# Kernel optimization log

Hardware: AMD Instinct MI355X
Metric: run time of the kernel (lower is better)

Reference implementation:

```python
import jax, jax.numpy as jnp
from jax import lax
import numpy as np


D_MODEL = 1024
BATCH = 32
SEQ = 2048
DEPTH = 2

HEAD_DIM = D_MODEL // 16
MIX_WIDTH = D_MODEL // 2
FOX_HEADS = MIX_WIDTH // HEAD_DIM
SWA_Q_HEADS = MIX_WIDTH // HEAD_DIM
SWA_KV_HEADS = 2
SWA_WINDOW = 128
MLSTM_HEADS = 4
MLSTM_HEAD_DIM = MIX_WIDTH // MLSTM_HEADS
CONV_WIDTH = 4
D_FF = 4 * D_MODEL
N_BRANCHES = 3
BLOCK = 128
ROPE_THETA = 10000.0
EPS = 1e-6

IN_SPLITS = (
    MIX_WIDTH, MIX_WIDTH, MIX_WIDTH, FOX_HEADS,
    SWA_Q_HEADS * HEAD_DIM, SWA_KV_HEADS * HEAD_DIM, SWA_KV_HEADS * HEAD_DIM,
    MIX_WIDTH, MIX_WIDTH, MIX_WIDTH, MLSTM_HEADS, MLSTM_HEADS, MIX_WIDTH,
    N_BRANCHES * D_MODEL,
)
IN_WIDTH = sum(IN_SPLITS)


def _rmsnorm(x, g):
    xf = x.astype(jnp.float32)
    y = xf * lax.rsqrt(jnp.mean(xf * xf, axis=-1, keepdims=True) + EPS)
    return (y * g.astype(jnp.float32)).astype(x.dtype)


def _rope_tables(seq, dim):
    inv = ROPE_THETA ** (-jnp.arange(0, dim, 2, dtype=jnp.float32) / dim)
    ang = jnp.arange(seq, dtype=jnp.float32)[:, None] * inv[None, :]
    return jnp.cos(ang), jnp.sin(ang)


def _rope(x, cos, sin):
    xf = x.astype(jnp.float32)
    x1, x2 = jnp.split(xf, 2, axis=-1)
    c = cos[None, :, None, :]
    s = sin[None, :, None, :]
    return jnp.concatenate([x1 * c - x2 * s, x1 * s + x2 * c], axis=-1).astype(x.dtype)


def _fox_attention(q, k, v, f_logit):
    B, S, H, Dh = q.shape
    nb = S // BLOCK
    scale = Dh ** -0.5
    c = jnp.cumsum(jax.nn.log_sigmoid(f_logit.astype(jnp.float32)), axis=1).transpose(0, 2, 1)
    qb = q.reshape(B, nb, BLOCK, H, Dh).transpose(1, 0, 2, 3, 4)
    cb = c.reshape(B, H, nb, BLOCK).transpose(2, 0, 1, 3)
    k_pos = jnp.arange(S)

    def one_block(args):
        i, qi, ci = args
        logits = jnp.einsum('bqhd,bshd->bhqs', qi, k, preferred_element_type=jnp.float32) * scale
        logits = logits + ci[..., :, None] - c[:, :, None, :]
        q_pos = i * BLOCK + jnp.arange(BLOCK)
        mask = k_pos[None, :] <= q_pos[:, None]
        p = jax.nn.softmax(jnp.where(mask, logits, -jnp.inf), axis=-1)
        return jnp.einsum('bhqs,bshd->bqhd', p.astype(v.dtype), v)

    out = lax.map(one_block, (jnp.arange(nb), qb, cb))
    return out.transpose(1, 0, 2, 3, 4).reshape(B, S, H * Dh)


def _swa_sink_attention(q, k, v, sinks):
    B, S, Hq, Dh = q.shape
    Hkv = k.shape[2]
    G = Hq // Hkv
    nb = S // BLOCK
    scale = Dh ** -0.5
    qb = q.reshape(B, nb, BLOCK, Hkv, G, Dh)

    def frame(t):
        tb = t.reshape(B, nb, BLOCK, Hkv, Dh)
        prev = jnp.pad(tb, ((0, 0), (1, 0), (0, 0), (0, 0), (0, 0)))[:, :-1]
        return jnp.concatenate([prev, tb], axis=2)

    kf, vf = frame(k), frame(v)
    logits = jnp.einsum('bnqhgd,bnkhd->bnhgqk', qb, kf, preferred_element_type=jnp.float32) * scale
    q_pos = jnp.arange(nb)[:, None, None] * BLOCK + jnp.arange(BLOCK)[None, :, None]
    k_pos = jnp.arange(nb)[:, None, None] * BLOCK - BLOCK + jnp.arange(2 * BLOCK)[None, None, :]
    mask = (k_pos <= q_pos) & (k_pos > q_pos - SWA_WINDOW) & (k_pos >= 0)
    logits = jnp.where(mask[None, :, None, None], logits, -jnp.inf)
    sink = jnp.broadcast_to(sinks.astype(jnp.float32).reshape(1, 1, Hkv, G, 1, 1), logits.shape[:-1] + (1,))
    p = jax.nn.softmax(jnp.concatenate([logits, sink], axis=-1), axis=-1)[..., :-1]
    out = jnp.einsum('bnhgqk,bnkhd->bnqhgd', p.astype(v.dtype), vf)
    return out.reshape(B, S, Hq * Dh)


def _causal_conv_silu(x, w, b):
    S = x.shape[1]
    W = w.shape[0]
    xp = jnp.pad(x, ((0, 0), (W - 1, 0), (0, 0)))
    y = b
    for j in range(W):
        y = y + xp[:, j:j + S] * w[j]
    return jax.nn.silu(y)


def _mlstm_chunkwise(q, k, v, i_logit, f_logit):
    B, S, H, Dh = q.shape
    L = BLOCK
    nc = S // L
    f32 = jnp.float32

    def chunks(t):
        return t.astype(f32).reshape(B, nc, L, H, -1).transpose(1, 0, 3, 2, 4)

    qc = chunks(q)
    kc = chunks(k) * (Dh ** -0.5)
    vc = chunks(v)
    ic = i_logit.astype(f32).reshape(B, nc, L, H).transpose(1, 0, 3, 2)
    bc = jnp.cumsum(jax.nn.log_sigmoid(f_logit.astype(f32)).reshape(B, nc, L, H).transpose(1, 0, 3, 2), axis=-1)
    causal = jnp.tril(jnp.ones((L, L), dtype=bool))

    def step(carry, xs):
        C, n, m = carry
        qi, ki, vi, ii, bi = xs
        a = bi + m[..., None]
        D = jnp.where(causal, bi[..., :, None] - bi[..., None, :] + ii[..., None, :], -jnp.inf)
        mt = jnp.maximum(a, jnp.max(D, axis=-1))
        w_inter = jnp.exp(a - mt)
        s = jnp.exp(D - mt[..., None]) * jnp.einsum('bhtd,bhsd->bhts', qi, ki)
        num = w_inter[..., None] * jnp.einsum('bhtd,bhde->bhte', qi, C) + jnp.einsum('bhts,bhse->bhte', s, vi)
        den = w_inter * jnp.einsum('bhtd,bhd->bht', qi, n) + jnp.sum(s, axis=-1)
        h = num / jnp.maximum(jnp.abs(den), jnp.exp(-mt))[..., None]
        bL = bi[..., -1]
        g = bL[..., None] - bi + ii
        m_new = jnp.maximum(bL + m, jnp.max(g, axis=-1))
        decay = jnp.exp(bL + m - m_new)
        wk = jnp.exp(g - m_new[..., None])
        C_new = decay[..., None, None] * C + jnp.einsum('bhs,bhsd,bhse->bhde', wk, ki, vi)
        n_new = decay[..., None] * n + jnp.einsum('bhs,bhsd->bhd', wk, ki)
        return (C_new, n_new, m_new), h

    init = (jnp.zeros((B, H, Dh, Dh), f32), jnp.zeros((B, H, Dh), f32), jnp.zeros((B, H), f32))
    _, hs = lax.scan(step, init, (qc, kc, vc, ic, bc))
    return hs.transpose(1, 0, 3, 2, 4).reshape(B, S, H, Dh)


def _hybrid_layer(x, cos, sin, norm_mix, w_in, fox_f_bias, fox_q_norm, fox_k_norm,
                  swa_q_norm, swa_k_norm, swa_sinks, conv_w, conv_b, mlstm_i_bias,
                  mlstm_f_bias, mlstm_out_norm, w_branch, w_out, norm_mlp, w_up, w_down):
    B, S, _ = x.shape
    h = _rmsnorm(x, norm_mix)
    u = jnp.einsum('bsd,de->bse', h, w_in)
    offsets = np.cumsum(IN_SPLITS)[:-1].tolist()
    fq, fk, fv, ff, sq, sk, sv, mq, mk, mv, mi, mf, mo, gl = jnp.split(u, offsets, axis=-1)

    def heads(t, n_heads):
        return t.reshape(B, S, n_heads, -1)

    y_fox = _fox_attention(_rmsnorm(heads(fq, FOX_HEADS), fox_q_norm),
                           _rmsnorm(heads(fk, FOX_HEADS), fox_k_norm),
                           heads(fv, FOX_HEADS), ff + fox_f_bias)
    sq = _rope(_rmsnorm(heads(sq, SWA_Q_HEADS), swa_q_norm), cos, sin)
    sk = _rope(_rmsnorm(heads(sk, SWA_KV_HEADS), swa_k_norm), cos, sin)
    y_swa = _swa_sink_attention(sq, sk, heads(sv, SWA_KV_HEADS), swa_sinks)
    qk = _causal_conv_silu(jnp.concatenate([mq, mk], axis=-1), conv_w, conv_b)
    mq, mk = jnp.split(qk, 2, axis=-1)
    hm = _mlstm_chunkwise(heads(mq, MLSTM_HEADS), heads(mk, MLSTM_HEADS), heads(mv, MLSTM_HEADS),
                          mi + mlstm_i_bias, mf + mlstm_f_bias)
    hm = _rmsnorm(hm, mlstm_out_norm.reshape(MLSTM_HEADS, MLSTM_HEAD_DIM)).reshape(B, S, MIX_WIDTH)
    y_mlstm = (hm * jax.nn.sigmoid(mo.astype(jnp.float32))).astype(x.dtype)

    gates = jax.nn.sigmoid(gl.reshape(B, S, N_BRANCHES, D_MODEL))
    merged = (gates[:, :, 0] * jnp.einsum('bsc,cd->bsd', y_fox, w_branch[0])
              + gates[:, :, 1] * jnp.einsum('bsc,cd->bsd', y_swa, w_branch[1])
              + gates[:, :, 2] * jnp.einsum('bsc,cd->bsd', y_mlstm, w_branch[2]))
    x = x + jnp.einsum('bsd,de->bse', merged, w_out)

    h2 = _rmsnorm(x, norm_mlp)
    act = jnp.square(jax.nn.relu(jnp.einsum('bsd,df->bsf', h2, w_up)))
    return x + jnp.einsum('bsf,fd->bsd', act, w_down)


def setup_inputs(seed: int = 0) -> dict:
    key = jax.random.key(seed)
    ks = jax.random.split(key, 20)
    f32 = jnp.float32
    nrm = lambda k, shape, s: jax.random.normal(k, shape, f32) * s
    gain = lambda k, shape: 1.0 + 0.05 * jax.random.normal(k, shape, f32)
    return {
        'x': nrm(ks[0], (BATCH, SEQ, D_MODEL), 1.0),
        'norm_mix': gain(ks[1], (DEPTH, D_MODEL)),
        'w_in': nrm(ks[2], (DEPTH, D_MODEL, IN_WIDTH), D_MODEL ** -0.5),
        'fox_f_bias': 3.0 + 0.5 * jax.random.normal(ks[3], (DEPTH, FOX_HEADS), f32),
        'fox_q_norm': gain(ks[4], (DEPTH, HEAD_DIM)),
        'fox_k_norm': gain(ks[5], (DEPTH, HEAD_DIM)),
        'swa_q_norm': gain(ks[6], (DEPTH, HEAD_DIM)),
        'swa_k_norm': gain(ks[7], (DEPTH, HEAD_DIM)),
        'swa_sinks': nrm(ks[8], (DEPTH, SWA_Q_HEADS), 0.5),
        'conv_w': nrm(ks[9], (DEPTH, CONV_WIDTH, 2 * MIX_WIDTH), CONV_WIDTH ** -0.5),
        'conv_b': nrm(ks[10], (DEPTH, 2 * MIX_WIDTH), 0.02),
        'mlstm_i_bias': nrm(ks[11], (DEPTH, MLSTM_HEADS), 0.1),
        'mlstm_f_bias': 3.0 + 0.5 * jax.random.normal(ks[12], (DEPTH, MLSTM_HEADS), f32),
        'mlstm_out_norm': gain(ks[13], (DEPTH, MIX_WIDTH)),
        'w_branch': nrm(ks[14], (DEPTH, N_BRANCHES, MIX_WIDTH, D_MODEL), MIX_WIDTH ** -0.5),
        'w_out': nrm(ks[15], (DEPTH, D_MODEL, D_MODEL), D_MODEL ** -0.5),
        'norm_mlp': gain(ks[16], (DEPTH, D_MODEL)),
        'w_up': nrm(ks[17], (DEPTH, D_MODEL, D_FF), D_MODEL ** -0.5),
        'w_down': nrm(ks[18], (DEPTH, D_FF, D_MODEL), D_FF ** -0.5),
    }


def reference(x, norm_mix, w_in, fox_f_bias, fox_q_norm, fox_k_norm, swa_q_norm, swa_k_norm,
              swa_sinks, conv_w, conv_b, mlstm_i_bias, mlstm_f_bias, mlstm_out_norm, w_branch,
              w_out, norm_mlp, w_up, w_down):
    S = x.shape[1]
    cos, sin = _rope_tables(S, HEAD_DIM)
    for l in range(DEPTH):
        x = _hybrid_layer(x, cos, sin, norm_mix[l], w_in[l], fox_f_bias[l], fox_q_norm[l],
                          fox_k_norm[l], swa_q_norm[l], swa_k_norm[l], swa_sinks[l], conv_w[l],
                          conv_b[l], mlstm_i_bias[l], mlstm_f_bias[l], mlstm_out_norm[l],
                          w_branch[l], w_out[l], norm_mlp[l], w_up[l], w_down[l])
    return x
```

## Files before the change

kernel.hip:

```cpp
#include <hip/hip_runtime.h>
#include <hip/hip_cooperative_groups.h>
#include <cstdio>
#include <cstdint>
#include <cmath>
namespace cg = cooperative_groups;
namespace pg8 {
#define PG8_LAS __attribute__((address_space(3)))
typedef unsigned short bf16_t;
typedef short bf16x8 __attribute__((ext_vector_type(8)));
typedef float f32x4 __attribute__((ext_vector_type(4)));
typedef unsigned u32x4 __attribute__((ext_vector_type(4)));
constexpr int BM = 256, BK = 64, HALF = 128, HTB = HALF * BK * 2  , STAGE_BYTES = 8 * HTB, NXCD = 8, WGM = 8;

__host__ __device__ __forceinline__ int lds_byte(int r, int c) { const int st = (r >> 4) * 2 + (c >> 5), rr = r & 15, cc = c & 31, ob = rr * 64 + cc * 2; return st * 1024 + (ob ^ (((ob >> 9) & 1) << 5)); }
__host__ __device__ __forceinline__ void stage_rc(int b, int& R, int& C) { const int st = b / 1024, sb = b % 1024, swz = sb ^ (((sb >> 9) & 1) << 5); R = (st >> 1) * 16 + swz / 64; C = (st & 1) * 32 + (swz % 64) / 2; }
__host__ __device__ __forceinline__ int perm32(int rho) { const int n = rho >> 4, i = rho & 15; return 8 * (i >> 2) + 4 * n + (i & 3); }

struct Unit { int pm, pn; };
struct Gemm { const bf16_t* A; const bf16_t* Bt; int M, N, K; };

struct StaticOrder {
    int nM, nN, nwg, G, c;
    __host__ __device__ void init(int M, int N, int G_, int c_) { nM = M / BM; nN = N / BM; nwg = nM * nN; G = G_; c = c_; }
    __host__ __device__ bool next(int i, Unit& u) const {
// ... 60 lines not shown
#pragma unroll
                        for (int e = 0; e < 4; ++e) { const float a = fmaxf(v0[e], 0.f), b = fmaxf(v1[e], 0.f); v0[e] = a * a; v1[e] = b * b; }
                        u32x4 w; w.x = pk2(v0[0], v0[1]); w.y = pk2(v0[2], v0[3]); w.z = pk2(v1[0], v1[1]); w.w = pk2(v1[2], v1[3]);
                        *(u32x4*)(out + (size_t)row * ldo + col) = w;
                    }
                }
            }
    }
};
struct EpiB {
    static constexpr bool PERM = false, AFTER_DRAIN = false;
    const float* resid; float* out; bf16_t* xb; float* rs;
    __device__ __forceinline__ void operator()(const f32x4 (&acc)[2][2][4][2], const Unit& u, int wr, int wc, int fr, int fq) const {
        const int row0 = u.pm * BM + wr * 64 + fr, colb = u.pn * BM + wc * 32 + 4 * fq;
#pragma unroll
        for (int ai = 0; ai < 2; ++ai)
#pragma unroll
            for (int m = 0; m < 4; ++m) {
                const int row = row0 + ai * HALF + m * 16; float ss = 0.f;
#pragma unroll
                for (int bj = 0; bj < 2; ++bj)
#pragma unroll
                    for (int n = 0; n < 2; ++n) {
                        const size_t off = (size_t)row * 1024 + colb + bj * HALF + n * 16;
                        const f32x4 x = *(const f32x4*)(resid + off) + acc[ai][bj][m][n];
                        *(f32x4*)(out + off) = x;
                        u32x2 w; w.x = pk2(x[0], x[1]); w.y = pk2(x[2], x[3]); *(u32x2*)(xb + off) = w;
                        ss += (x[0] * x[0] + x[1] * x[1]) + (x[2] * x[2] + x[3] * x[3]);
                    }
                ss += __shfl_xor(ss, 16); ss += __shfl_xor(ss, 32);
                if (fq == 0) rs[(size_t)row * 16 + u.pn * 4 + wc] = ss;
            }
    }
};

template <class Epi, class Sched, bool ALIGN_EPI = false, bool SP2 = false>
__device__ __forceinline__ void gemm_phase(PG8_LAS unsigned char* lds, const Gemm g, const Sched& S, const Epi& E) {
    int tid_ = threadIdx.x; asm volatile("" : "+v"(tid_));
    const int tid = tid_, wid = __builtin_amdgcn_readfirstlane(tid >> 6), lane = tid & 63, wr = wid >> 2, wc = wid & 3, fr = lane & 15, fq = lane >> 4;
    const int K = g.K, nt = K / BK;
    unsigned voffA[2], voffB[2];
#pragma unroll
    for (int i = 0; i < 2; ++i) { int R, C; stage_rc(tid * 16 + i * 8192, R, C); const int Rb = Epi::PERM ? ((R & ~31) + perm32(R & 31)) : R;
        voffA[i] = (unsigned)(R * K + C) * 2u; voffB[i] = (unsigned)(Rb * K + C) * 2u; }
    const size_t kstep = (size_t)(BK * 2);
    const size_t hstep = (size_t)HALF * K * 2;
    const size_t tstep = 2 * hstep;
    const unsigned ldsw = (unsigned)wid * 1024u;
    const int aoff = lds_byte(wr * 64 + fr, fq * 8), boff = lds_byte(wc * 32 + fr, fq * 8);
#define PG8_SA(b, h) (((b) * 2 + (h)) * HTB)
#define PG8_SB(b, h) ((4 + (b) * 2 + (h)) * HTB)
#define PG8_STAGE(bufoff, gbase, voff) do { _Pragma("unroll") for (int _i = 0; _i < 2; ++_i) \
        __builtin_amdgcn_global_load_lds((const unsigned*)((const char*)(gbase) + (voff)[_i]), (PG8_LAS unsigned*)(lds + (bufoff) + ldsw + _i * 8192), 16, 0, 0); } while (0)
#define PG8_LDA(dst, b, h) do { _Pragma("unroll") for (int m = 0; m < 4; ++m) _Pragma("unroll") for (int k = 0; k < 2; ++k) dst[m][k] = *(const PG8_LAS bf16x8*)(lds + PG8_SA(b, h) + aoff + m * 2048 + k * 1024); } while (0)
#define PG8_LDB(dst, b, h) do { _Pragma("unroll") for (int n = 0; n < 2; ++n) _Pragma("unroll") for (int k = 0; k < 2; ++k) dst[n][k] = *(const PG8_LAS bf16x8*)(lds + PG8_SB(b, h) + boff + n * 2048 + k * 1024); } while (0)
#define PG8_MMA(ai, bj, At, Bt) do { __builtin_amdgcn_s_setprio(1); _Pragma("unroll") for (int m = 0; m < 4; ++m) _Pragma("unroll") for (int n = 0; n < 2; ++n) _Pragma("unroll") for (int k = 0; k < 2; ++k) \
        acc[ai][bj][m][n] = __builtin_amdgcn_mfma_f32_16x16x32_bf16(Bt[n][k], At[m][k], acc[ai][bj][m][n], 0, 0, 0); __builtin_amdgcn_s_setprio(0); } while (0)
#define PG8_WAIT_V(n) asm volatile("s_waitcnt vmcnt(" #n ")" ::: "memory")
#define PG8_WAIT_L(n) asm volatile("s_waitcnt lgkmcnt(" #n ")" ::: "memory")
#define PG8_BAR __builtin_amdgcn_s_barrier()
#define PG8_SCHED __builtin_amdgcn_sched_barrier(0)
    Unit cur, nxt; int ui = 0;
    if (!S.next(0, cur)) return;
    f32x4 acc[2][2][4][2];
#pragma unroll
    for (int a = 0; a < 2; ++a)
// ... 395 lines not shown
            for (int i = 0; i < 16; ++i) if (16 * hh + i <= r) sc[i] = -INFINITY;
        }
        float tm = sc[0];
#pragma unroll
        for (int i = 1; i < 16; ++i) tm = fmaxf(tm, sc[i]);
        tm = fmaxf(tm, __shfl_xor(tm, 32));
        const float mn = fmaxf(m, tm), alpha = __builtin_amdgcn_exp2f(m - mn);
        m = mn;
        float ps = 0.f;
#pragma unroll
        for (int i = 0; i < 16; ++i) { sc[i] = __builtin_amdgcn_exp2f(sc[i] - mn); ps += sc[i]; }
        lsum = lsum * alpha + ps;
#pragma unroll
        for (int i = 0; i < 16; ++i) { o0[i] *= alpha; o1[i] *= alpha; }
        u32x4 pw0, pw1;
        pw0.x = pk2(sc[0], sc[1]); pw0.y = pk2(sc[2], sc[3]); pw0.z = pk2(sc[4], sc[5]); pw0.w = pk2(sc[6], sc[7]);
        pw1.x = pk2(sc[8], sc[9]); pw1.y = pk2(sc[10], sc[11]); pw1.z = pk2(sc[12], sc[13]); pw1.w = pk2(sc[14], sc[15]);
        const bf16x8 pf0 = __builtin_bit_cast(bf16x8, pw0), pf1 = __builtin_bit_cast(bf16x8, pw1);
        o0 = MFMA32(vf[0][0], pf0, o0); o0 = MFMA32(vf[0][1], pf1, o0);
        o1 = MFMA32(vf[1][0], pf0, o1); o1 = MFMA32(vf[1][1], pf1, o1);
    }
    float lt = lsum + __shfl_xor(lsum, 32);
    if (SWA) lt += __builtin_amdgcn_exp2f(sink2 - m);
    const float inv = 1.f / lt;
    bf16_t* yrow = Y + (size_t)(q0 + r) * 512 + 4 * hh;
#pragma unroll
    for (int g = 0; g < 4; ++g) {
        u32x2 a, c;
        a.x = pk2(o0[4 * g] * inv, o0[4 * g + 1] * inv); a.y = pk2(o0[4 * g + 2] * inv, o0[4 * g + 3] * inv);
        c.x = pk2(o1[4 * g] * inv, o1[4 * g + 1] * inv); c.y = pk2(o1[4 * g + 2] * inv, o1[4 * g + 3] * inv);
        *(u32x2*)(yrow + 8 * g) = a; *(u32x2*)(yrow + 32 + 8 * g) = c;
    }
}
__device__ __forceinline__ void m1_item(unsigned char* ws, int it, int lane) {
    const int r = lane & 31, hh = lane >> 5;
    const int dvt = it & 3, c = (it >> 2) & 15, bh = it >> 6;
    const bf16_t* VTp = (const bf16_t*)(ws + O_MVT) + ((size_t)bh * 128 + dvt * 32 + r) * SEQ + c * 128 + 8 * hh;
    const bf16_t* KTp = (const bf16_t*)(ws + O_KT) + ((size_t)bh * 128 + r) * SEQ + c * 128 + 8 * hh;
    const float* MPp = (const float*)(ws + O_MP) + (size_t)bh * SEQ + c * 128 + 8 * hh;
    const float mx = ((const float*)(ws + O_MCH))[(bh * 16 + c) * 4 + 1];
    f32x16 acc[4];
#pragma unroll
    for (int d = 0; d < 4; ++d)
#pragma unroll
        for (int i = 0; i < 16; ++i) acc[d][i] = 0.f;
    float dn[4] = {0.f, 0.f, 0.f, 0.f};
#pragma unroll 1
    for (int st = 0; st < 8; ++st) {
        const bf16x8 vf = *(const bf16x8*)(VTp + 16 * st);
        const f32x4 pa = *(const f32x4*)(MPp + 16 * st), pb = *(const f32x4*)(MPp + 16 * st + 4);
        float wk[8];
#pragma unroll
        for (int e = 0; e < 4; ++e) { wk[e] = __expf(pa[e] - mx); wk[4 + e] = __expf(pb[e] - mx); }
#pragma unroll
        for (int d = 0; d < 4; ++d) {
            const u32x4 kr = *(const u32x4*)(KTp + (size_t)d * 32 * SEQ + 16 * st);
            const float k0 = bflo(kr.x) * wk[0], k1 = bfhi(kr.x) * wk[1], k2 = bflo(kr.y) * wk[2], k3 = bfhi(kr.y) * wk[3];
            const float k4 = bflo(kr.z) * wk[4], k5 = bfhi(kr.z) * wk[5], k6 = bflo(kr.w) * wk[6], k7 = bfhi(kr.w) * wk[7];
            dn[d] += ((k0 + k1) + (k2 + k3)) + ((k4 + k5) + (k6 + k7));
            u32x4 kw; kw.x = pk2(k0, k1); kw.y = pk2(k2, k3); kw.z = pk2(k4, k5); kw.w = pk2(k6, k7);
            acc[d] = MFMA32(vf, __builtin_bit_cast(bf16x8, kw), acc[d]);
        }
    }
    bf16_t* DCT = (bf16_t*)(ws + O_DCT) + (size_t)(bh * 16 + c) * 16384;
#pragma unroll
    for (int d = 0; d < 4; ++d) {
#pragma unroll
        for (int g4 = 0; g4 < 4; ++g4) { bf16_t* pg = DCT + (dvt * 32 + 8 * g4 + 4 * hh) * 128 + d * 32 + r; asm volatile("" : "+v"(pg));
            pg[0] = (bf16_t)pk2(acc[d][4 * g4], 0.f); pg[128] = (bf16_t)pk2(acc[d][4 * g4 + 1], 0.f); pg[256] = (bf16_t)pk2(acc[d][4 * g4 + 2], 0.f); pg[384] = (bf16_t)pk2(acc[d][4 * g4 + 3], 0.f); }
        const float t = dn[d] + __shfl_xor(dn[d], 32);
        if (dvt == 0 && hh == 0) ((float*)(ws + O_DN))[(bh * 16 + c) * 128 + d * 32 + r] = t;
    }
}
__device__ __forceinline__ void phase_m2(unsigned char* ws, int gtid, int NT) {
    const float* MCH = (const float*)(ws + O_MCH);
    for (int e = gtid; e < BG * 4 * 8192; e += NT) {
        const int bh = e >> 13, pp = e & 8191;
        float c0 = 0.f, c1 = 0.f;
        for (int c = 0; c < 16; ++c) {
            const size_t off = (size_t)(bh * 16 + c) * 16384 + 2 * pp;
            *(unsigned*)((bf16_t*)(ws + O_CT) + off) = pk2(c0, c1);
            const float dec = MCH[(bh * 16 + c) * 4 + 2]; const unsigned d = *(const unsigned*)((const bf16_t*)(ws + O_DCT) + off);
            c0 = dec * c0 + bflo(d); c1 = dec * c1 + bfhi(d);
        }
    }
    for (int e = gtid; e < BG * 4 * 128; e += NT) {
        const int bh = e >> 7, dk = e & 127; float n = 0.f;
        for (int c = 0; c < 16; ++c) { const size_t off = (size_t)(bh * 16 + c) * 128 + dk; ((float*)(ws + O_NN))[off] = n; n = MCH[(bh * 16 + c) * 4 + 2] * n + ((const float*)(ws + O_DN))[off]; }
    }
}
__device__ __forceinline__ void m3_item(unsigned char* ws, int l, int it, int lane) {
    const int r = lane & 31, hh = lane >> 5;
    const int pr = ((r >> 2) & 1) * 16 + ((r >> 4) & 1) * 8 + ((r >> 3) & 1) * 4 + (r & 3);
    const int tt = 3 - (it & 3), c = (it >> 2) & 15, bh = it >> 6, b = bh >> 2, h = bh & 3;
    const int ts = c * 128 + tt * 32 + r;
    const size_t trow = (size_t)b * SEQ + ts;
    bf16x8 qf[8];
    const bf16_t* Qp = (const bf16_t*)(ws + O_MQC) + trow * 512 + h * 128 + 8 * hh;
#pragma unroll
    for (int k = 0; k < 8; ++k) qf[k] = *(const bf16x8*)(Qp + 16 * k);
    const float Et = ((const float*)(ws + O_ME))[(size_t)bh * SEQ + ts], bt = ((const float*)(ws + O_MBT))[(size_t)bh * SEQ + ts];
    const float mc = ((const float*)(ws + O_MCH))[(bh * 16 + c) * 4];
    const float winter = __expf(mc - Et);
    f32x16 acc[4];
#pragma unroll
    for (int d = 0; d < 4; ++d)
#pragma unroll
        for (int i = 0; i < 16; ++i) acc[d][i] = 0.f;
    const bf16_t* CTp = (const bf16_t*)(ws + O_CT) + (size_t)(bh * 16 + c) * 16384 + (size_t)r * 128 + 8 * hh;
    const float* NNp = (const float*)(ws + O_NN) + (size_t)(bh * 16 + c) * 128 + 8 * hh;
    float qn = 0.f;
#pragma unroll
    for (int k = 0; k < 8; ++k) {
#pragma unroll
        for (int d = 0; d < 4; ++d) acc[d] = MFMA32(*(const bf16x8*)(CTp + (size_t)d * 32 * 128 + 16 * k), qf[k], acc[d]);
        const f32x4 na = *(const f32x4*)(NNp + 16 * k), nb = *(const f32x4*)(NNp + 16 * k + 4);
        const u32x4 qw = __builtin_bit_cast(u32x4, qf[k]);
        qn += bflo(qw.x) * na[0] + bfhi(qw.x) * na[1] + bflo(qw.y) * na[2] + bfhi(qw.y) * na[3] + bflo(qw.z) * nb[0] + bfhi(qw.z) * nb[1] + bflo(qw.w) * nb[2] + bfhi(qw.w) * nb[3];
        if (k & 1) asm volatile("" ::: "memory");
    }
    qn += __shfl_xor(qn, 32);
#pragma unroll
    for (int d = 0; d < 4; ++d)
#pragma unroll
        for (int i = 0; i < 16; ++i) acc[d][i] *= winter;
    float dpart = 0.f;
    const bf16_t* Kb = (const bf16_t*)(ws + O_MKC) + ((size_t)b * SEQ + c * 128 + pr) * 512 + h * 128 + 8 * hh;
    const bf16_t* Vb = (const bf16_t*)(ws + O_MVT) + ((size_t)bh * 128 + r) * SEQ + c * 128 + 16 * hh;
    const float* MPb = (const float*)(ws + O_MP) + (size_t)bh * SEQ + c * 128 + 16 * hh;
    for (int st = 0; st <= tt; ++st) {
        f32x16 sc;
#pragma unroll
        for (int i = 0; i < 16; ++i) sc[i] = 0.f;
#pragma unroll
        for (int k = 0; k < 8; ++k) { sc = MFMA32(*(const bf16x8*)(Kb + (size_t)st * 32 * 512 + 16 * k), qf[k], sc); if (k == 3) asm volatile("" ::: "memory"); }
        asm volatile("" ::: "memory");
#pragma unroll
        for (int g = 0; g < 4; ++g) { const f32x4 pv = *(const f32x4*)(MPb + st * 32 + 4 * g);
#pragma unroll
            for (int e = 0; e < 4; ++e) { const int i = 4 * g + e;
                const bool ok = (st < tt) || (16 * hh + i <= r);
                const float w = ok ? __expf(pv[e] - Et) : 0.f;
                sc[i] = ok ? sc[i] * w : 0.f; dpart += sc[i]; } }
        u32x4 pw0, pw1;
        pw0.x = pk2(sc[0], sc[1]); pw0.y = pk2(sc[2], sc[3]); pw0.z = pk2(sc[4], sc[5]); pw0.w = pk2(sc[6], sc[7]);
        pw1.x = pk2(sc[8], sc[9]); pw1.y = pk2(sc[10], sc[11]); pw1.z = pk2(sc[12], sc[13]); pw1.w = pk2(sc[14], sc[15]);
        const bf16x8 pf0 = __builtin_bit_cast(bf16x8, pw0), pf1 = __builtin_bit_cast(bf16x8, pw1);
#pragma unroll
        for (int d = 0; d < 4; ++d) {
            acc[d] = MFMA32(*(const bf16x8*)(Vb + (size_t)d * 32 * SEQ + st * 32), pf0, acc[d]);
            acc[d] = MFMA32(*(const bf16x8*)(Vb + (size_t)d * 32 * SEQ + st * 32 + 8), pf1, acc[d]);
        }
    }
    const float den = winter * qn + (dpart + __shfl_xor(dpart, 32));
    const float dinv = 1.f / fmaxf(fabsf(den), __expf(-(bt + Et)));
    float ss = 0.f;
#pragma unroll
    for (int d = 0; d < 4; ++d)
#pragma unroll
        for (int i = 0; i < 16; ++i) { acc[d][i] *= dinv; ss += acc[d][i] * acc[d][i]; }
    ss += __shfl_xor(ss, 32);
    const float rn = rsqrtf(ss * (1.f / 128.f) + EPS);
    const float* onorm = (const float*)(ws + O_PAR) + PAR_ON + l * 512 + h * 128 + 4 * hh;
    const bf16_t* mo = (const bf16_t*)(ws + O_U) + trow * LDU + UC_MO + h * 128 + 4 * hh;
    bf16_t* y = (bf16_t*)(ws + O_Y) + (size_t)2 * MG * 512 + trow * 512 + h * 128 + 4 * hh;
#pragma unroll
    for (int d = 0; d < 4; ++d)
#pragma unroll
        for (int g = 0; g < 4; ++g) {
            const int dv = d * 32 + 8 * g;
            const f32x4 wn = *(const f32x4*)(onorm + dv); const u32x2 og = *(const u32x2*)(mo + dv);
            const float y0 = acc[d][4 * g] * rn * wn[0] * sigm(bflo(og.x)), y1 = acc[d][4 * g + 1] * rn * wn[1] * sigm(bfhi(og.x));
            const float y2 = acc[d][4 * g + 2] * rn * wn[2] * sigm(bflo(og.y)), y3 = acc[d][4 * g + 3] * rn * wn[3] * sigm(bfhi(og.y));
            u32x2 o; o.x = pk2(y0, y1); o.y = pk2(y2, y3); *(u32x2*)(y + dv) = o;
            if (g & 1) asm volatile("" ::: "memory");
        }
}

#define XB_TMO      128
#define XB_XCNT(j)  (256  + 64 * (j))
#define XB_XSUB(j)  (1280 + 64 * (j))
#define XB_XGEN(j)  (2304 + 64 * (j))
#define XB_TOP      3328
#define XB_TOPGEN   3392
// ... 41 lines not shown
        const unsigned old = xb_add(&bar[XB_XSUB(b.x)], 1u);
        const unsigned gen = old / nloc;
        if (old + 1u == (gen + 1u) * nloc) {
            __builtin_amdgcn_fence(__ATOMIC_RELEASE, "agent");
            asm volatile("s_waitcnt vmcnt(0)" ::: "memory");
            const unsigned og = xb_add(&bar[XB_TOP], 1u);
            const unsigned tg = og / nx;
            if (og + 1u == (tg + 1u) * nx) xb_add(&bar[XB_TOPGEN], 1u);
            else XB_SPIN(xb_ld(&bar[XB_TOPGEN]) == tg, bar);
            __builtin_amdgcn_fence(__ATOMIC_ACQUIRE, "agent");
            xb_add(&bar[XB_XGEN(b.x)], 1u);
            asm volatile("s_waitcnt vmcnt(0)" ::: "memory");
        } else {
            XB_SPIN(xb_ld(&bar[XB_XGEN(b.x)]) == gen, bar);
            __builtin_amdgcn_fence(__ATOMIC_ACQUIRE, "agent");
            asm volatile("s_waitcnt vmcnt(0)" ::: "memory");
        }
    }
    __syncthreads();
}


__global__ void __launch_bounds__(NTHR, 2) fwd_kernel(KP p) {
    extern __shared__ __attribute__((aligned(16))) unsigned char lds_raw[];
    LAS unsigned char* lds = (LAS unsigned char*)lds_raw;
    cg::grid_group grid = cg::this_grid();
    const int tid = threadIdx.x, lane0 = tid & 63, wave = __builtin_amdgcn_readfirstlane(tid >> 6);
    const int G = gridDim.x, gw0 = blockIdx.x * NWAVES + wave, NWV = G * NWAVES, NT = G * NTHR;
    unsigned char* ws0 = p.ws;
    volatile LAS unsigned* MISC = (volatile LAS unsigned*)(lds + 131072);
    if (tid < 64) MISC[tid] = 0u;
    __syncthreads();
    XcdBarrier bar = xcd_barrier_post((unsigned*)(ws0 + O_BAR), MISC + 8);
    int pc = 0;
#ifndef PM
#define PM 0xFFFF
#endif
#ifndef PROBE_ID
#define PROBE_ID -1
#define PROBE_REP 1
#endif
#define PH_BEGIN(id) if (((PM >> (id)) & 1) && pc >= p.ph_lo && pc < p.ph_hi) { for (int rep_ = 0; rep_ < ((PROBE_ID == (id)) ? PROBE_REP : 1); ++rep_) { unsigned char* ws = ws0; int lane = lane0, gw = gw0; asm volatile("" : "+s"(ws), "+v"(lane), "+s"(gw)); const int gtid = gw * 64 + lane; (void)gtid;
#define PH_END } } ++pc; if (pc > p.ph_lo && pc < p.ph_hi) { if (pc == 1) grid.sync(); else xcd_barrier(bar); }

    PH_BEGIN(0) phase_p0(p, ws, lds, gw, NWV, wave, lane); PH_END

    for (int g = 0; g < NG; ++g) {
        const size_t goff = (size_t)g * MG * DM;
#define XB ((bf16_t*)(ws + O_XB))
#define RS ((float*)(ws + O_RS))
#define U ((bf16_t*)(ws + O_U))
        PH_BEGIN(1) phase_x0(p.in[0] + goff, XB, RS, gw, NWV, lane); PH_END
        for (int l = 0; l < DEPTH; ++l) {
            PH_BEGIN(2) {
                pg8::Gemm gm{XB, (const bf16_t*)(ws + O_WIN) + (size_t)l * NINP * DM, MG, NINP, DM}; pg8::StaticOrder S; S.init(MG, NINP, G, (int)blockIdx.x);
                pg8::EpiA E{0, 0, RS, U, LDU, (float*)(ws + O_SG), nullptr, 0, nullptr};
                pg8::gemm_phase<pg8::EpiA, pg8::StaticOrder, true, true>(lds, gm, S, E);
            } PH_END
            PH_BEGIN(3) {
                constexpr int N_SCAN = BG * 12, N_HN3 = 3 * (MG / 8), N_HK = MG / 32, N_ST = 34 * (MG / 64);
                for (int it = gw; it < N_SCAN + N_HN3 + N_HK + N_ST; it += NWV) {
                    if (it < N_SCAN) gate_scan_item(ws, l, it, lane);
                    else if (it < N_SCAN + N_HN3) { const int r_ = it - N_SCAN; headnorm_item(ws, l, r_ % 3, r_ / 3, lane); }
                    else if (it < N_SCAN + N_HN3 + N_HK) headnorm_item(ws, l, 3, it - N_SCAN - N_HN3, lane);
                    else stream_item(ws, l, it - N_SCAN - N_HN3 - N_HK, lane);
                }
            } PH_END
            PH_BEGIN(4) {
#ifndef PM4
#define PM4 7
#endif
                if (PM4 & 1) for (int it = gw; it < BG * 4 * 16 * 4; it += NWV) m1_item(ws, it, lane);
                if (PM4 & 2) for (int it = gw; it < BG * 8 * 32; it += NWV) {
                    const int b = it >> 8, h = (it >> 5) & 7, pi = it & 31;
                    const bf16_t* Q = (const bf16_t*)(ws + O_FQN) + (size_t)b * SEQ * 512 + h * 64; const bf16_t* K = (const bf16_t*)(ws + O_FKN) + (size_t)b * SEQ * 512 + h * 64;
                    const bf16_t* VT = (const bf16_t*)(ws + O_FVT) + (size_t)(b * 8 + h) * 64 * SEQ; const float* C = (const float*)(ws + O_FC) + (size_t)(b * 8 + h) * SEQ;
                    bf16_t* Y = (bf16_t*)(ws + O_Y) + (size_t)b * SEQ * 512 + h * 64;
                    attn_qtile<false>(Q, K, 512, VT, C, 0.f, Y, 63 - pi, lane);
                    attn_qtile<false>(Q, K, 512, VT, C, 0.f, Y, pi, lane);
                }
                if (PM4 & 4) for (int it = gw; it < BG * 8 * 64; it += NWV) {
                    const int b = it >> 9, hq = (it >> 6) & 7, qt = it & 63, hk = hq >> 2;
                    const bf16_t* Q = (const bf16_t*)(ws + O_SQR) + (size_t)b * SEQ * 512 + hq * 64; const bf16_t* K = (const bf16_t*)(ws + O_SKR) + (size_t)b * SEQ * 128 + hk * 64;
                    const bf16_t* VT = (const bf16_t*)(ws + O_SVT) + (size_t)(b * 2 + hk) * 64 * SEQ;
                    bf16_t* Y = (bf16_t*)(ws + O_Y) + (size_t)MG * 512 + (size_t)b * SEQ * 512 + hq * 64;
                    attn_qtile<true>(Q, K, 128, VT, nullptr, ((const float*)(ws + O_PAR))[PAR_SINK + l * 8 + hq] * LOG2E, Y, qt, lane);
                }
            } PH_END
            PH_BEGIN(5) phase_m2(ws, gtid, NT); PH_END
            PH_BEGIN(6) { for (int it = gw; it < BG * 4 * 16 * 4; it += NWV) m3_item(ws, l, it, lane); } PH_END
            PH_BEGIN(7) {
                for (int b3 = 0; b3 < 3; ++b3) {
                    pg8::Gemm gm{(const bf16_t*)(ws + O_Y) + (size_t)b3 * MG * 512, (const bf16_t*)(ws + O_WB) + (size_t)(l * 3 + b3) * DM * 512, MG, DM, 512}; pg8::StaticOrder S; S.init(MG, DM, G, (int)blockIdx.x);
                    pg8::EpiA E{1, b3, nullptr, (bf16_t*)(ws + O_MRG), DM, nullptr, U + UC_G + b3 * DM, LDU, (float*)(ws + O_TMP)};
                    pg8::gemm_phase<pg8::EpiA, pg8::StaticOrder, true, true>(lds, gm, S, E);
                }
            } PH_END
            PH_BEGIN(8) {
                pg8::Gemm gm{(const bf16_t*)(ws + O_MRG), (const bf16_t*)(ws + O_WOUT) + (size_t)l * DM * DM, MG, DM, DM}; pg8::StaticOrder S; S.init(MG, DM, G, (int)blockIdx.x);
                pg8::EpiB E{(l == 0 ? p.in[0] : (const float*)p.out) + goff, p.out + goff, XB, RS};
                pg8::gemm_phase<pg8::EpiB, pg8::StaticOrder, true, true>(lds, gm, S, E);
            } PH_END
            PH_BEGIN(9) {
                pg8::Gemm gm{XB, (const bf16_t*)(ws + O_WUP) + (size_t)l * FF * DM, MG, FF, DM}; pg8::StaticOrder S; S.init(MG, FF, G, (int)blockIdx.x);
                pg8::EpiA E{2, 0, RS, U  , FF, nullptr, nullptr, 0, nullptr};
                pg8::gemm_phase<pg8::EpiA, pg8::StaticOrder, true, true>(lds, gm, S, E);
            } PH_END
            PH_BEGIN(10) {
                pg8::Gemm gm{U  , (const bf16_t*)(ws + O_WDN) + (size_t)l * DM * FF, MG, DM, FF}; pg8::StaticOrder S; S.init(MG, DM, G, (int)blockIdx.x);
                pg8::EpiB E{(const float*)p.out + goff, p.out + goff, XB, RS};
                pg8::gemm_phase<pg8::EpiB, pg8::StaticOrder, true, true>(lds, gm, S, E);
            } PH_END
        }
    }
}
constexpr int N_PHASES = 1 + NG * (1 + DEPTH * 9);

#ifndef MK_MULTI
#define MK_MULTI 0
#endif
extern "C" void kernel_launch(void* const* d_in, const int* in_sizes, int n_in, void* d_out, int out_size, void* d_ws, size_t ws_size, hipStream_t stream) {
    static int grid = 0;
    if (grid == 0) {
        if (n_in != 19 || out_size != NB * SEQ * DM || ws_size < WS_NEED) { fprintf(stderr, "kernel_launch: unexpected problem (n_in %d out %d ws %zu need %zu)\n", n_in, out_size, ws_size, (size_t)WS_NEED); grid = -1; return; }
        int dev = 0, cus = 0, per_cu = 0;
        hipGetDevice(&dev); hipDeviceGetAttribute(&cus, hipDeviceAttributeMultiprocessorCount, dev);
        if (hipFuncSetAttribute((const void*)fwd_kernel, hipFuncAttributeMaxDynamicSharedMemorySize, LDS_BYTES) != hipSuccess) { fprintf(stderr, "kernel_launch: hipFuncSetAttribute failed\n"); grid = -1; return; }
        hipOccupancyMaxActiveBlocksPerMultiprocessor(&per_cu, (const void*)fwd_kernel, NTHR, LDS_BYTES);
        (void)hipGetLastError();
        if (per_cu < 1) { fprintf(stderr, "kernel_launch: occupancy query says %d blocks per CU\n", per_cu); per_cu = 1; }
        grid = cus;
    }
    if (grid < 0) return;
    if (hipMemsetAsync((char*)d_ws + O_BAR, 0, 16384, stream) != hipSuccess) { fprintf(stderr, "kernel_launch: memset failed\n"); return; }
    KP a{};
    for (int i = 0; i < 19; ++i) a.in[i] = (const float*)d_in[i];
    a.out = (float*)d_out; a.ws = (unsigned char*)d_ws;
#if MK_MULTI
    for (int ph = 0; ph < N_PHASES; ++ph) { a.ph_lo = ph; a.ph_hi = ph + 1; hipLaunchKernelGGL(fwd_kernel, dim3(grid), dim3(NTHR), LDS_BYTES, stream, a); }
#else
    a.ph_lo = 0; a.ph_hi = N_PHASES;
    void* args[] = {&a};
    hipError_t e = hipLaunchCooperativeKernel((const void*)fwd_kernel, dim3(grid), dim3(NTHR), args, LDS_BYTES, stream);
    if (e != hipSuccess) fprintf(stderr, "kernel_launch: cooperative launch failed: %s (grid %d)\n", hipGetErrorString(e), grid);
#endif
}
// ... 1 lines not shown
```

Before: 9.192 ms.

## Share K/V tiles via LDS across waves in attention, fuse branch GEMMs, dedicate scan waves

Attention moves from per-wave q-tiles that each stream K/V from global memory to a block-cooperative kernel. Eight waves share K/V (and gate cumsum) tiles staged through a triple-buffered LDS ring, which cuts redundant global reads. The three branch GEMMs become one GEMM with a diagonal schedule and a fused gating and summing epilogue. The gate scan now runs on dedicated waves separate from the headnorm and stream work, and the phase loop is flattened into a switch. The new attention path adds block-wide syncs and makes all waves wait on the longest tile range, and the merged GEMM depends on partial sums in tmp being written in a fixed order.

```diff
diff --git a/kernel.hip b/kernel.hip
--- a/kernel.hip
+++ b/kernel.hip
@@ -116,6 +116,43 @@
                 if (fq == 0) rs[(size_t)row * 16 + u.pn * 4 + wc] = ss;
             }
     }
+};
+
+struct EpiM {
+    static constexpr bool PERM = true, AFTER_DRAIN = false;
+    int nM; bf16_t* out; const bf16_t* gate; int ldg; float* tmp;
+    __device__ __forceinline__ void operator()(const f32x4 (&acc)[2][2][4][2], const Unit& u, int wr, int wc, int fr, int fq) const {
+        const int sub = u.pn >> 2, pm = u.pm - sub * nM, pn = u.pn & 3;
+        const int row0 = pm * BM + wr * 64 + fr, colb = pn * BM + wc * 32 + 8 * fq;
+        const bf16_t* gb = gate + sub * 1024;
+#pragma unroll
+        for (int ai = 0; ai < 2; ++ai)
+#pragma unroll
+            for (int m = 0; m < 4; ++m) {
+                const int row = row0 + ai * HALF + m * 16;
+#pragma unroll
+                for (int bj = 0; bj < 2; ++bj) {
+                    const int col = colb + bj * HALF;
+                    const f32x4 v0 = acc[ai][bj][m][0], v1 = acc[ai][bj][m][1];
+                    const u32x4 g = *(const u32x4*)(gb + (size_t)row * ldg + col);
+                    f32x4 p0 = {v0[0] * bflo(g.x), v0[1] * bfhi(g.x), v0[2] * bflo(g.y), v0[3] * bfhi(g.y)};
+                    f32x4 p1 = {v1[0] * bflo(g.z), v1[1] * bfhi(g.z), v1[2] * bflo(g.w), v1[3] * bfhi(g.w)};
+                    float* tp = tmp + (size_t)row * 1024 + col;
+                    if (sub == 0) { *(f32x4*)tp = p0; *(f32x4*)(tp + 4) = p1; }
+                    else if (sub == 1) { *(f32x4*)tp = *(const f32x4*)tp + p0; *(f32x4*)(tp + 4) = *(const f32x4*)(tp + 4) + p1; }
+                    else { p0 = p0 + *(const f32x4*)tp; p1 = p1 + *(const f32x4*)(tp + 4);
+                        u32x4 w; w.x = pk2(p0[0], p0[1]); w.y = pk2(p0[2], p0[3]); w.z = pk2(p1[0], p1[1]); w.w = pk2(p1[2], p1[3]);
+                        *(u32x4*)(out + (size_t)row * 1024 + col) = w; }
+                }
+            }
+    }
+};
+struct DiagOrder {
+    StaticOrder S; int nM;
+    __host__ __device__ void init(int M, int N, int G_, int c_) { S.init(M, N, G_, c_); nM = M / BM; }
+    __host__ __device__ bool next(int i, Unit& u) const { Unit v; if (!S.next(i / 3, v)) return false; const int b = i % 3; u.pm = b * nM + v.pm; u.pn = b * 4 + v.pn; return true; }
+    __device__ __forceinline__ void a_ready(const Unit&) const {}
+    __device__ __forceinline__ void done(const Unit&) const {}
 };
 
 template <class Epi, class Sched, bool ALIGN_EPI = false, bool SP2 = false>
@@ -577,6 +614,110 @@
         *(u32x2*)(yrow + 8 * g) = a; *(u32x2*)(yrow + 32 + 8 * g) = c;
     }
 }
+constexpr int AT_SLOT = 10240, AT_K = 0, AT_V = 4608, AT_C = 9728;
+template <bool SWA>
+__device__ __forceinline__ void attn_block(LAS unsigned char* lds, const bf16_t* __restrict__ Q, const bf16_t* __restrict__ K, int kpitch, const bf16_t* __restrict__ VT,
+                                           const float* __restrict__ C, float sink2, bf16_t* __restrict__ Y, int qt, int t_lo, int t_hi, int wave, int lane) {
+    const int r = lane & 31, hh = lane >> 5;
+    const int pr = ((r >> 2) & 1) * 16 + ((r >> 4) & 1) * 8 + ((r >> 3) & 1) * 4 + (r & 3);
+    const int q0 = qt * 32;
+    const bool isK = wave < 4; const int chunk = (wave & 3) * 64 + lane;
+    const bf16_t* gsrc = isK ? K + (size_t)(chunk >> 3) * kpitch + (chunk & 7) * 8 : VT + (size_t)(chunk >> 2) * SEQ + (chunk & 3) * 8;
+    const int gstep = isK ? 32 * kpitch : 32;
+    const int ldst = isK ? AT_K + (chunk >> 3) * 144 + (chunk & 7) * 16 : AT_V + (chunk >> 2) * 80 + (chunk & 3) * 16;
+    const bool doC = !SWA && wave == 0 && lane < 8;
+#define AB_LD(t_) (*(const u32x4*)(gsrc + (size_t)((t_) < t_hi ? (t_) : t_hi) * gstep))
+#define AB_LDC(t_) (*(const u32x4*)(C + ((t_) < t_hi ? (t_) : t_hi) * 32 + lane * 4))
+#define AB_WR(t_, v_, c_) do { LAS unsigned char* sl_ = lds + ((t_) % 3) * AT_SLOT; *(LAS u32x4*)(sl_ + ldst) = (v_); if (doC) *(LAS u32x4*)(sl_ + AT_C + lane * 16) = (c_); } while (0)
+    u32x4 sa = AB_LD(t_lo), s0 = AB_LD(t_lo + 1), s1 = AB_LD(t_lo + 2), s2;
+    u32x4 ca = {0u, 0u, 0u, 0u}, c0 = ca, c1 = ca, c2 = ca;
+    if (doC) { ca = AB_LDC(t_lo); c0 = AB_LDC(t_lo + 1); c1 = AB_LDC(t_lo + 2); }
+    bf16x8 qf[4];
+#pragma unroll
+    for (int st = 0; st < 4; ++st) qf[st] = *(const bf16x8*)(Q + (size_t)(q0 + r) * 512 + 16 * st + 8 * hh);
+    float cq = 0.f; if (!SWA) cq = C[q0 + r];
+    float m = -1e30f, lsum = 0.f;
+    f32x16 o0, o1;
+#pragma unroll
+    for (int i = 0; i < 16; ++i) { o0[i] = 0.f; o1[i] = 0.f; }
+    AB_WR(t_lo, sa, ca);
+    for (int t = t_lo; t <= t_hi; ++t) {
+        s2 = AB_LD(t + 3); if (doC) c2 = AB_LDC(t + 3);
+        if (t + 1 <= t_hi) AB_WR(t + 1, s0, c0);
+        s0 = s1; s1 = s2; c0 = c1; c1 = c2;
+        __syncthreads();
+        const bool active = SWA ? (t <= qt && t >= qt - 4) : (t <= qt);
+        if (active) {
+            const LAS unsigned char* sl = lds + (t % 3) * AT_SLOT;
+            bf16x8 kf[4], vf[2][2]; f32x4 ckv[4];
+#pragma unroll
+            for (int st = 0; st < 4; ++st) kf[st] = *(const LAS bf16x8*)(sl + AT_K + pr * 144 + 32 * st + 16 * hh);
+            if (!SWA) {
+#pragma unroll
+                for (int g = 0; g < 4; ++g) ckv[g] = *(const LAS f32x4*)(sl + AT_C + 64 * hh + 16 * g);
+            }
+#pragma unroll
+            for (int dh = 0; dh < 2; ++dh)
+#pragma unroll
+                for (int s = 0; s < 2; ++s) vf[dh][s] = *(const LAS bf16x8*)(sl + AT_V + (dh * 32 + r) * 80 + 32 * hh + 16 * s);
+            __builtin_amdgcn_sched_barrier(0);
+            f32x16 sc;
+#pragma unroll
+            for (int i = 0; i < 16; ++i) sc[i] = 0.f;
+#pragma unroll
+            for (int st = 0; st < 4; ++st) sc = MFMA32(kf[st], qf[st], sc);
+            if (!SWA) {
+#pragma unroll
+                for (int g = 0; g < 4; ++g) { const f32x4 ck = ckv[g];
+#pragma unroll
+                    for (int e = 0; e < 4; ++e) sc[4 * g + e] += cq - ck[e]; }
+            }
+            if (t == qt) {
+#pragma unroll
+                for (int i = 0; i < 16; ++i) if (16 * hh + i > r) sc[i] = -INFINITY;
+            }
+            if (SWA && t == qt - 4) {
+#pragma unroll
+                for (int i = 0; i < 16; ++i) if (16 * hh + i <= r) sc[i] = -INFINITY;
+            }
+            float tm = sc[0];
+#pragma unroll
+            for (int i = 1; i < 16; ++i) tm = fmaxf(tm, sc[i]);
+            tm = fmaxf(tm, __shfl_xor(tm, 32));
+            if (__any(tm > m)) {
+                const float mn = fmaxf(m, tm), alpha = __builtin_amdgcn_exp2f(m - mn);
+                m = mn; lsum *= alpha;
+#pragma unroll
+                for (int i = 0; i < 16; ++i) { o0[i] *= alpha; o1[i] *= alpha; }
+            }
+            float ps = 0.f;
+#pragma unroll
+            for (int i = 0; i < 16; ++i) { sc[i] = __builtin_amdgcn_exp2f(sc[i] - m); ps += sc[i]; }
+            lsum += ps;
+            u32x4 pw0, pw1;
+            pw0.x = pk2(sc[0], sc[1]); pw0.y = pk2(sc[2], sc[3]); pw0.z = pk2(sc[4], sc[5]); pw0.w = pk2(sc[6], sc[7]);
+            pw1.x = pk2(sc[8], sc[9]); pw1.y = pk2(sc[10], sc[11]); pw1.z = pk2(sc[12], sc[13]); pw1.w = pk2(sc[14], sc[15]);
+            const bf16x8 pf0 = __builtin_bit_cast(bf16x8, pw0), pf1 = __builtin_bit_cast(bf16x8, pw1);
+            o0 = MFMA32(vf[0][0], pf0, o0); o0 = MFMA32(vf[0][1], pf1, o0);
+            o1 = MFMA32(vf[1][0], pf0, o1); o1 = MFMA32(vf[1][1], pf1, o1);
+        }
+    }
+    __syncthreads();
+#undef AB_LD
+#undef AB_LDC
+#undef AB_WR
+    float lt = lsum + __shfl_xor(lsum, 32);
+    if (SWA) lt += __builtin_amdgcn_exp2f(sink2 - m);
+    const float inv = 1.f / lt;
+    bf16_t* yrow = Y + (size_t)(q0 + r) * 512 + 4 * hh;
+#pragma unroll
+    for (int g = 0; g < 4; ++g) {
+        u32x2 a, c;
+        a.x = pk2(o0[4 * g] * inv, o0[4 * g + 1] * inv); a.y = pk2(o0[4 * g + 2] * inv, o0[4 * g + 3] * inv);
+        c.x = pk2(o1[4 * g] * inv, o1[4 * g + 1] * inv); c.y = pk2(o1[4 * g + 2] * inv, o1[4 * g + 3] * inv);
+        *(u32x2*)(yrow + 8 * g) = a; *(u32x2*)(yrow + 32 + 8 * g) = c;
+    }
+}
 __device__ __forceinline__ void m1_item(unsigned char* ws, int it, int lane) {
     const int r = lane & 31, hh = lane >> 5;
     const int dvt = it & 3, c = (it >> 2) & 15, bh = it >> 6;
@@ -611,7 +752,7 @@
 #pragma unroll
     for (int d = 0; d < 4; ++d) {
 #pragma unroll
-        for (int g4 = 0; g4 < 4; ++g4) { bf16_t* pg = DCT + (dvt * 32 + 8 * g4 + 4 * hh) * 128 + d * 32 + r; asm volatile("" : "+v"(pg));
+        for (int g4 = 0; g4 < 4; ++g4) { int og = (dvt * 32 + 8 * g4 + 4 * hh) * 128 + d * 32 + r; asm volatile("" : "+v"(og)); bf16_t* pg = DCT + og;
             pg[0] = (bf16_t)pk2(acc[d][4 * g4], 0.f); pg[128] = (bf16_t)pk2(acc[d][4 * g4 + 1], 0.f); pg[256] = (bf16_t)pk2(acc[d][4 * g4 + 2], 0.f); pg[384] = (bf16_t)pk2(acc[d][4 * g4 + 3], 0.f); }
         const float t = dn[d] + __shfl_xor(dn[d], 32);
         if (dvt == 0 && hh == 0) ((float*)(ws + O_DN))[(bh * 16 + c) * 128 + d * 32 + r] = t;
@@ -662,7 +803,7 @@
         const f32x4 na = *(const f32x4*)(NNp + 16 * k), nb = *(const f32x4*)(NNp + 16 * k + 4);
         const u32x4 qw = __builtin_bit_cast(u32x4, qf[k]);
         qn += bflo(qw.x) * na[0] + bfhi(qw.x) * na[1] + bflo(qw.y) * na[2] + bfhi(qw.y) * na[3] + bflo(qw.z) * nb[0] + bfhi(qw.z) * nb[1] + bflo(qw.w) * nb[2] + bfhi(qw.w) * nb[3];
-        if (k & 1) asm volatile("" ::: "memory");
+        asm volatile("" ::: "memory");
     }
     qn += __shfl_xor(qn, 32);
 #pragma unroll
@@ -695,6 +836,7 @@
         for (int d = 0; d < 4; ++d) {
             acc[d] = MFMA32(*(const bf16x8*)(Vb + (size_t)d * 32 * SEQ + st * 32), pf0, acc[d]);
             acc[d] = MFMA32(*(const bf16x8*)(Vb + (size_t)d * 32 * SEQ + st * 32 + 8), pf1, acc[d]);
+            if (d == 1) asm volatile("" ::: "memory");
         }
     }
     const float den = winter * qn + (dpart + __shfl_xor(dpart, 32));
@@ -802,7 +944,6 @@
     if (tid < 64) MISC[tid] = 0u;
     __syncthreads();
     XcdBarrier bar = xcd_barrier_post((unsigned*)(ws0 + O_BAR), MISC + 8);
-    int pc = 0;
 #ifndef PM
 #define PM 0xFFFF
 #endif
@@ -810,78 +951,91 @@
 #define PROBE_ID -1
 #define PROBE_REP 1
 #endif
-#define PH_BEGIN(id) if (((PM >> (id)) & 1) && pc >= p.ph_lo && pc < p.ph_hi) { for (int rep_ = 0; rep_ < ((PROBE_ID == (id)) ? PROBE_REP : 1); ++rep_) { unsigned char* ws = ws0; int lane = lane0, gw = gw0; asm volatile("" : "+s"(ws), "+v"(lane), "+s"(gw)); const int gtid = gw * 64 + lane; (void)gtid;
-#define PH_END } } ++pc; if (pc > p.ph_lo && pc < p.ph_hi) { if (pc == 1) grid.sync(); else xcd_barrier(bar); }
-
-    PH_BEGIN(0) phase_p0(p, ws, lds, gw, NWV, wave, lane); PH_END
-
-    for (int g = 0; g < NG; ++g) {
-        const size_t goff = (size_t)g * MG * DM;
+#ifndef PM4
+#define PM4 7
+#endif
 #define XB ((bf16_t*)(ws + O_XB))
 #define RS ((float*)(ws + O_RS))
 #define U ((bf16_t*)(ws + O_U))
-        PH_BEGIN(1) phase_x0(p.in[0] + goff, XB, RS, gw, NWV, lane); PH_END
-        for (int l = 0; l < DEPTH; ++l) {
-            PH_BEGIN(2) {
+    for (int pc = p.ph_lo; pc < p.ph_hi; ++pc) {
+        int id = 0, g = 0, l = 0;
+        if (pc > 0) { const int q_ = pc - 1, r_ = q_ % (1 + DEPTH * 9); g = q_ / (1 + DEPTH * 9); if (r_ == 0) id = 1; else { l = (r_ - 1) / 9; id = 2 + (r_ - 1) % 9; } }
+        const size_t goff = (size_t)g * MG * DM;
+        const int nrep = (PROBE_ID == id) ? PROBE_REP : 1;
+        for (int rep_ = 0; rep_ < nrep; ++rep_) {
+            size_t zo_ = 0; int lane = lane0, gw = gw0; asm volatile("" : "+s"(zo_), "+v"(lane), "+s"(gw));
+            unsigned char* ws = p.ws + zo_;
+            const int gtid = gw * 64 + lane; (void)gtid;
+            if (!((PM >> id) & 1)) continue;
+            switch (id) {
+    case 0: { phase_p0(p, ws, lds, gw, NWV, wave, lane); } break;
+
+        case 1: { phase_x0(p.in[0] + goff, XB, RS, gw, NWV, lane); } break;
+            case 2: { {
                 pg8::Gemm gm{XB, (const bf16_t*)(ws + O_WIN) + (size_t)l * NINP * DM, MG, NINP, DM}; pg8::StaticOrder S; S.init(MG, NINP, G, (int)blockIdx.x);
                 pg8::EpiA E{0, 0, RS, U, LDU, (float*)(ws + O_SG), nullptr, 0, nullptr};
                 pg8::gemm_phase<pg8::EpiA, pg8::StaticOrder, true, true>(lds, gm, S, E);
-            } PH_END
-            PH_BEGIN(3) {
+            } } break;
+            case 3: { {
                 constexpr int N_SCAN = BG * 12, N_HN3 = 3 * (MG / 8), N_HK = MG / 32, N_ST = 34 * (MG / 64);
-                for (int it = gw; it < N_SCAN + N_HN3 + N_HK + N_ST; it += NWV) {
-                    if (it < N_SCAN) gate_scan_item(ws, l, it, lane);
-                    else if (it < N_SCAN + N_HN3) { const int r_ = it - N_SCAN; headnorm_item(ws, l, r_ % 3, r_ / 3, lane); }
-                    else if (it < N_SCAN + N_HN3 + N_HK) headnorm_item(ws, l, 3, it - N_SCAN - N_HN3, lane);
-                    else stream_item(ws, l, it - N_SCAN - N_HN3 - N_HK, lane);
+                const int sw = (wave == 7 && (int)blockIdx.x < N_SCAN) ? (int)blockIdx.x : -1;
+                if (sw >= 0) { for (int it = sw; it < N_SCAN; it += G) gate_scan_item(ws, l, it, lane); }
+                else {
+                    const int nscanw = (N_SCAN < G ? N_SCAN : G);
+                    const int wi = (int)blockIdx.x < nscanw ? (int)blockIdx.x * 7 + wave : nscanw * 7 + ((int)blockIdx.x - nscanw) * 8 + wave;
+                    const int nw = NWV - nscanw;
+                    for (int it = wi; it < N_HN3 + N_HK + N_ST; it += nw) {
+                        if (it < N_HN3) headnorm_item(ws, l, it % 3, it / 3, lane);
+                        else if (it < N_HN3 + N_HK) headnorm_item(ws, l, 3, it - N_HN3, lane);
+                        else stream_item(ws, l, it - N_HN3 - N_HK, lane);
+                    }
                 }
-            } PH_END
-            PH_BEGIN(4) {
-#ifndef PM4
-#define PM4 7
-#endif
+            } } break;
+            case 4: { {
                 if (PM4 & 1) for (int it = gw; it < BG * 4 * 16 * 4; it += NWV) m1_item(ws, it, lane);
-                if (PM4 & 2) for (int it = gw; it < BG * 8 * 32; it += NWV) {
-                    const int b = it >> 8, h = (it >> 5) & 7, pi = it & 31;
+                __syncthreads();
+                if (PM4 & 2) for (int it = (int)blockIdx.x; it < BG * 8 * 4; it += G) {
+                    const int b = it >> 5, h = (it >> 2) & 7, jp = it & 3;
                     const bf16_t* Q = (const bf16_t*)(ws + O_FQN) + (size_t)b * SEQ * 512 + h * 64; const bf16_t* K = (const bf16_t*)(ws + O_FKN) + (size_t)b * SEQ * 512 + h * 64;
                     const bf16_t* VT = (const bf16_t*)(ws + O_FVT) + (size_t)(b * 8 + h) * 64 * SEQ; const float* C = (const float*)(ws + O_FC) + (size_t)(b * 8 + h) * SEQ;
                     bf16_t* Y = (bf16_t*)(ws + O_Y) + (size_t)b * SEQ * 512 + h * 64;
-                    attn_qtile<false>(Q, K, 512, VT, C, 0.f, Y, 63 - pi, lane);
-                    attn_qtile<false>(Q, K, 512, VT, C, 0.f, Y, pi, lane);
+                    attn_block<false>(lds, Q, K, 512, VT, C, 0.f, Y, 8 * (7 - jp) + wave, 0, 8 * (7 - jp) + 7, wave, lane);
+                    attn_block<false>(lds, Q, K, 512, VT, C, 0.f, Y, 8 * jp + wave, 0, 8 * jp + 7, wave, lane);
                 }
-                if (PM4 & 4) for (int it = gw; it < BG * 8 * 64; it += NWV) {
-                    const int b = it >> 9, hq = (it >> 6) & 7, qt = it & 63, hk = hq >> 2;
+                if (PM4 & 4) for (int it = (int)blockIdx.x; it < BG * 2 * 32; it += G) {
+                    const int b = it >> 6, hk = (it >> 5) & 1, u = it & 31, hq = hk * 4 + (wave & 3), qt = 2 * u + (wave >> 2);
                     const bf16_t* Q = (const bf16_t*)(ws + O_SQR) + (size_t)b * SEQ * 512 + hq * 64; const bf16_t* K = (const bf16_t*)(ws + O_SKR) + (size_t)b * SEQ * 128 + hk * 64;
                     const bf16_t* VT = (const bf16_t*)(ws + O_SVT) + (size_t)(b * 2 + hk) * 64 * SEQ;
                     bf16_t* Y = (bf16_t*)(ws + O_Y) + (size_t)MG * 512 + (size_t)b * SEQ * 512 + hq * 64;
-                    attn_qtile<true>(Q, K, 128, VT, nullptr, ((const float*)(ws + O_PAR))[PAR_SINK + l * 8 + hq] * LOG2E, Y, qt, lane);
+                    attn_block<true>(lds, Q, K, 128, VT, nullptr, ((const float*)(ws + O_PAR))[PAR_SINK + l * 8 + hq] * LOG2E, Y, qt, (2 * u > 4 ? 2 * u - 4 : 0), 2 * u + 1, wave, lane);
                 }
-            } PH_END
-            PH_BEGIN(5) phase_m2(ws, gtid, NT); PH_END
-            PH_BEGIN(6) { for (int it = gw; it < BG * 4 * 16 * 4; it += NWV) m3_item(ws, l, it, lane); } PH_END
-            PH_BEGIN(7) {
-                for (int b3 = 0; b3 < 3; ++b3) {
-                    pg8::Gemm gm{(const bf16_t*)(ws + O_Y) + (size_t)b3 * MG * 512, (const bf16_t*)(ws + O_WB) + (size_t)(l * 3 + b3) * DM * 512, MG, DM, 512}; pg8::StaticOrder S; S.init(MG, DM, G, (int)blockIdx.x);
-                    pg8::EpiA E{1, b3, nullptr, (bf16_t*)(ws + O_MRG), DM, nullptr, U + UC_G + b3 * DM, LDU, (float*)(ws + O_TMP)};
-                    pg8::gemm_phase<pg8::EpiA, pg8::StaticOrder, true, true>(lds, gm, S, E);
-                }
-            } PH_END
-            PH_BEGIN(8) {
+            } } break;
+            case 5: { phase_m2(ws, gtid, NT); } break;
+            case 6: { { for (int it = gw; it < BG * 4 * 16 * 4; it += NWV) m3_item(ws, l, it, lane); } } break;
+            case 7: { {
+                pg8::Gemm gm{(const bf16_t*)(ws + O_Y), (const bf16_t*)(ws + O_WB) + (size_t)l * 3 * DM * 512, 3 * MG, 3 * DM, 512}; pg8::DiagOrder S; S.init(MG, DM, G, (int)blockIdx.x);
+                pg8::EpiM E{MG / 256, (bf16_t*)(ws + O_MRG), U + UC_G, LDU, (float*)(ws + O_TMP)};
+                pg8::gemm_phase<pg8::EpiM, pg8::DiagOrder, true, true>(lds, gm, S, E);
+            } } break;
+            case 8: { {
                 pg8::Gemm gm{(const bf16_t*)(ws + O_MRG), (const bf16_t*)(ws + O_WOUT) + (size_t)l * DM * DM, MG, DM, DM}; pg8::StaticOrder S; S.init(MG, DM, G, (int)blockIdx.x);
                 pg8::EpiB E{(l == 0 ? p.in[0] : (const float*)p.out) + goff, p.out + goff, XB, RS};
                 pg8::gemm_phase<pg8::EpiB, pg8::StaticOrder, true, true>(lds, gm, S, E);
-            } PH_END
-            PH_BEGIN(9) {
+            } } break;
+            case 9: { {
                 pg8::Gemm gm{XB, (const bf16_t*)(ws + O_WUP) + (size_t)l * FF * DM, MG, FF, DM}; pg8::StaticOrder S; S.init(MG, FF, G, (int)blockIdx.x);
                 pg8::EpiA E{2, 0, RS, U  , FF, nullptr, nullptr, 0, nullptr};
                 pg8::gemm_phase<pg8::EpiA, pg8::StaticOrder, true, true>(lds, gm, S, E);
-            } PH_END
-            PH_BEGIN(10) {
+            } } break;
+            case 10: { {
                 pg8::Gemm gm{U  , (const bf16_t*)(ws + O_WDN) + (size_t)l * DM * FF, MG, DM, FF}; pg8::StaticOrder S; S.init(MG, DM, G, (int)blockIdx.x);
                 pg8::EpiB E{(const float*)p.out + goff, p.out + goff, XB, RS};
                 pg8::gemm_phase<pg8::EpiB, pg8::StaticOrder, true, true>(lds, gm, S, E);
-            } PH_END
-        }
+            } } break;
+            default: break;
+            }
+        }
+        if (pc + 1 < p.ph_hi) { if (pc == 0) grid.sync(); else xcd_barrier(bar); }
     }
 }
 constexpr int N_PHASES = 1 + NG * (1 + DEPTH * 9);
```

After: 8.398 ms. 1.09x faster.
